# Kernel optimization log

Hardware: AMD Instinct MI355X
Metric: run time of the kernel (lower is better)

Reference implementation:

```python
"""Hybrid decoder trunk: DEPTH layers of one parallel-head-group mixer sub-layer (Hymba-style).

Each layer: h = RMSNorm(x); a single combined input projection of h is partitioned into three
head groups, each with its own SiLU gate path:
  A) LongNet-style dilated sliding-window attention, causal, (window, dilation) in
     (128,1),(512,4),(2048,16). Every A head evaluates all three patterns with the same q/k/v and
     mixes them by their softmax denominators (log-sum-exp weights). QK-norm, NoPE.
  B) Forgetting attention (FoX): causal softmax attention with logit bias c[t]-c[s],
     c = cumsum(log sigmoid(w_f.h + b_f)). QK-norm, NoPE, 128-query blocks.
  C) Gated linear attention (GLA), chunked: S_t = diag(alpha_t) S_{t-1} + k_t^T v_t,
     o_t = q_t S_t, alpha_t = sigmoid(W2 W1 h + b)^(1/16); per-head RMS output norm.
Branch outputs times SiLU(gate) are concatenated and mapped by one output projection; residual add.
Input x: (BATCH, SEQ, D_MODEL) float32. Output: (BATCH, SEQ, D_MODEL).
"""
import jax, jax.numpy as jnp
from jax import lax
import numpy as np

D_MODEL = 2048
BATCH = 1
SEQ = 8192
DEPTH = 4

HEAD_DIM = 64
MIX_WIDTH = D_MODEL
A_WIDTH = 3 * MIX_WIDTH // 8
A_HEADS = A_WIDTH // HEAD_DIM
DILATED_BRANCHES = ((128, 1), (512, 4), (2048, 16))
BAND_BLOCK = 128
B_WIDTH = MIX_WIDTH // 4
B_HEADS = B_WIDTH // HEAD_DIM
FOX_BLOCK = 128
C_VWIDTH = MIX_WIDTH - A_WIDTH - B_WIDTH
C_HEADS = 4
C_DV = C_VWIDTH // C_HEADS
C_DK = C_DV // 2
C_KWIDTH = C_HEADS * C_DK
GATE_RANK = 16
GATE_TEMP = 16.0
GLA_CHUNK = 64
RMS_EPS = 1e-6

IN_SPLITS = (A_WIDTH, A_WIDTH, A_WIDTH, A_WIDTH,
             B_WIDTH, B_WIDTH, B_WIDTH, B_WIDTH, B_HEADS,
             C_KWIDTH, C_KWIDTH, C_VWIDTH, C_VWIDTH, GATE_RANK)
IN_WIDTH = int(sum(IN_SPLITS))
SPLIT_IDX = [int(i) for i in np.cumsum(IN_SPLITS)[:-1]]


def rms_norm(x, g):
    xf = x.astype(jnp.float32)
    y = xf * lax.rsqrt(jnp.mean(xf * xf, axis=-1, keepdims=True) + RMS_EPS)
    return (y * g.astype(jnp.float32)).astype(x.dtype)


def dilated_branch(q, k, v, window, dilation):
    """Causal dilated window attention. q,k,v: [B,S,H,hd]. Query t attends to t - j*dilation,
    j = 0..window//dilation. Returns out [B,S,H,hd] f32 and log-sum-exp [B,S,H] f32."""
    bsz, s, h, hd = q.shape
    steps = window // dilation
    L = s // dilation
    nb = -(-L // BAND_BLOCK)
    lp = nb * BAND_BLOCK

    def to_blocks(t):
        t = t.reshape(bsz, L, dilation, h, hd).transpose(0, 2, 1, 3, 4)
        t = jnp.pad(t, ((0, 0), (0, 0), (0, lp - L), (0, 0), (0, 0)))
        return t.reshape(bsz, dilation, nb, BAND_BLOCK, h, hd)

    def with_prev(t):
        prev = jnp.pad(t[:, :, :-1], ((0, 0), (0, 0), (1, 0), (0, 0), (0, 0), (0, 0)))
        return jnp.concatenate([prev, t], axis=3)

    qb = to_blocks(q)
    kb = with_prev(to_blocks(k))
    vb = with_prev(to_blocks(v))
    logits = jnp.einsum('brnqhe,brnkhe->brnhqk', qb, kb,
                        preferred_element_type=jnp.float32)
    qi = BAND_BLOCK + jnp.arange(BAND_BLOCK)
    ki = jnp.arange(2 * BAND_BLOCK)
    rel = qi[:, None] - ki[None, :]
    band = (rel >= 0) & (rel <= steps)
    key_idx = jnp.arange(nb)[:, None, None] * BAND_BLOCK - BAND_BLOCK + ki[None, None, :]
    mask = band[None] & (key_idx >= 0)
    logits = jnp.where(mask[None, None, :, None], logits, -jnp.inf)
    m = jnp.max(logits, axis=-1, keepdims=True)
    p = jnp.exp(logits - m)
    den = jnp.sum(p, axis=-1)
    out = jnp.einsum('brnhqk,brnkhe->brnqhe', p, vb.astype(jnp.float32))
    out = out / jnp.swapaxes(den, -1, -2)[..., None]
    lse = m[..., 0] + jnp.log(den)
    out = out.reshape(bsz, dilation, lp, h, hd)[:, :, :L]
    out = out.transpose(0, 2, 1, 3, 4).reshape(bsz, s, h, hd)
    lse = jnp.swapaxes(lse, -1, -2).reshape(bsz, dilation, lp, h)[:, :, :L]
    lse = lse.transpose(0, 2, 1, 3).reshape(bsz, s, h)
    return out, lse


def dilated_mixture(q, k, v):
    outs, lses = [], []
    for window, dilation in DILATED_BRANCHES:
        o, l = dilated_branch(q, k, v, window, dilation)
        outs.append(o)
        lses.append(l)
    wts = jax.nn.softmax(jnp.stack(lses), axis=0)
    return jnp.einsum('nbsh,nbshe->bshe', wts, jnp.stack(outs))


def forgetting_attention(q, k, v, log_f):
    """q,k,v: [B,S,H,hd]; log_f: [B,S,H] f32. Causal softmax with bias c[t]-c[s]."""
    bsz, s, h, hd = q.shape
    nb = s // FOX_BLOCK
    c = jnp.cumsum(log_f, axis=1)
    c_keys = jnp.swapaxes(c, 1, 2)
    qb = q.reshape(bsz, nb, FOX_BLOCK, h, hd).swapaxes(0, 1)
    cb = c.reshape(bsz, nb, FOX_BLOCK, h).swapaxes(0, 1)
    kpos = jnp.arange(s)
    vf = v.astype(jnp.float32)

    def block(args):
        qi, ci, i = args
        logits = jnp.einsum('bqhe,bkhe->bhqk', qi, k, preferred_element_type=jnp.float32)
        logits = logits + jnp.swapaxes(ci, 1, 2)[..., None] - c_keys[:, :, None, :]
        qpos = i * FOX_BLOCK + jnp.arange(FOX_BLOCK)
        logits = jnp.where(kpos[None, :] <= qpos[:, None], logits, -jnp.inf)
        p = jax.nn.softmax(logits, axis=-1)
        return jnp.einsum('bhqk,bkhe->bqhe', p, vf)

    out = lax.map(block, (qb, cb, jnp.arange(nb)))
    return out.swapaxes(0, 1).reshape(bsz, s, h, hd)


def gla_chunked(q, k, v, log_a):
    """q,k: [B,S,H,dk]; v: [B,S,H,dv]; log_a: [B,S,H,dk] f32 (<= 0). Returns [B,S,H,dv] f32."""
    bsz, s, h, dk = q.shape
    dv = v.shape[-1]
    n = s // GLA_CHUNK

    def chunks(t):
        return t.astype(jnp.float32).reshape(bsz, n, GLA_CHUNK, *t.shape[2:]).swapaxes(0, 1)

    tri = jnp.tril(jnp.ones((GLA_CHUNK, GLA_CHUNK), dtype=bool))

    def step(state, inp):
        qc, kc, vc, ac = inp
        bc = jnp.cumsum(ac, axis=1)
        diff = bc[:, :, None] - bc[:, None, :]
        decay = jnp.exp(jnp.where(tri[None, :, :, None, None], diff, -jnp.inf))
        attn = jnp.einsum('bthd,bshd,btshd->bhts', qc, kc, decay)
        o = (jnp.einsum('bhts,bshv->bthv', attn, vc)
             + jnp.einsum('bthd,bhdv->bthv', qc * jnp.exp(bc), state))
        b_last = bc[:, -1]
        new_state = (state * jnp.exp(b_last)[..., None]
                     + jnp.einsum('bshd,bshv->bhdv', kc * jnp.exp(b_last[:, None] - bc), vc))
        return new_state, o

    state0 = jnp.zeros((bsz, h, dk, dv), jnp.float32)
    _, out = lax.scan(step, state0, (chunks(q), chunks(k), chunks(v), chunks(log_a)))
    return out.swapaxes(0, 1).reshape(bsz, s, h, dv)


def hybrid_layer(x, norm_g, w_in, a_q_gain, a_k_gain, b_q_gain, b_k_gain, fox_bias,
                 gla_gate_up, gla_gate_bias, gla_out_gain, w_out):
    bsz, s, _ = x.shape
    h = rms_norm(x, norm_g)
    proj = jnp.einsum('bsd,de->bse', h, w_in)
    (aq, ak, av, az, bq, bk, bv, bz, bf, cq, ck, cv, cz, cr) = jnp.split(proj, SPLIT_IDX, axis=-1)
    scale = HEAD_DIM ** -0.5

    heads_a = lambda t: t.reshape(bsz, s, A_HEADS, HEAD_DIM)
    qa = rms_norm(heads_a(aq), a_q_gain) * scale
    ka = rms_norm(heads_a(ak), a_k_gain)
    out_a = dilated_mixture(qa, ka, heads_a(av)).reshape(bsz, s, A_WIDTH)

    heads_b = lambda t: t.reshape(bsz, s, B_HEADS, HEAD_DIM)
    qb = rms_norm(heads_b(bq), b_q_gain) * scale
    kb = rms_norm(heads_b(bk), b_k_gain)
    log_f = jax.nn.log_sigmoid(bf.astype(jnp.float32) + fox_bias.astype(jnp.float32))
    out_b = forgetting_attention(qb, kb, heads_b(bv), log_f).reshape(bsz, s, B_WIDTH)

    qc = cq.reshape(bsz, s, C_HEADS, C_DK) * (C_DK ** -0.5)
    kc = ck.reshape(bsz, s, C_HEADS, C_DK)
    vc = cv.reshape(bsz, s, C_HEADS, C_DV)
    gate_logit = jnp.einsum('bsr,rk->bsk', cr, gla_gate_up) + gla_gate_bias
    log_a = (jax.nn.log_sigmoid(gate_logit.astype(jnp.float32)) / GATE_TEMP)
    log_a = log_a.reshape(bsz, s, C_HEADS, C_DK)
    out_c = rms_norm(gla_chunked(qc, kc, vc, log_a), gla_out_gain).reshape(bsz, s, C_VWIDTH)

    mixed = jnp.concatenate([
        out_a.astype(h.dtype) * jax.nn.silu(az),
        out_b.astype(h.dtype) * jax.nn.silu(bz),
        out_c.astype(h.dtype) * jax.nn.silu(cz)], axis=-1)
    return x + jnp.einsum('bse,ed->bsd', mixed, w_out)


def setup_inputs(seed: int = 0) -> dict:
    key = jax.random.key(seed)
    ks = jax.random.split(key, 13)
    nrm = jax.random.normal
    f32 = jnp.float32
    x = nrm(ks[0], (BATCH, SEQ, D_MODEL), f32)
    norm_g = 1.0 + 0.02 * nrm(ks[1], (DEPTH, D_MODEL), f32)
    w_in = nrm(ks[2], (DEPTH, D_MODEL, IN_WIDTH), f32) * D_MODEL ** -0.5
    a_q_gain = 1.0 + 0.02 * nrm(ks[3], (DEPTH, HEAD_DIM), f32)
    a_k_gain = 1.0 + 0.02 * nrm(ks[4], (DEPTH, HEAD_DIM), f32)
    b_q_gain = 1.0 + 0.02 * nrm(ks[5], (DEPTH, HEAD_DIM), f32)
    b_k_gain = 1.0 + 0.02 * nrm(ks[6], (DEPTH, HEAD_DIM), f32)
    fox_bias = (jnp.linspace(0.0, 6.0, B_HEADS, dtype=f32)[None, :]
                + 0.1 * nrm(ks[7], (DEPTH, B_HEADS), f32))
    gla_gate_up = nrm(ks[8], (DEPTH, GATE_RANK, C_KWIDTH), f32) * GATE_RANK ** -0.5
    gla_gate_bias = 0.1 * nrm(ks[9], (DEPTH, C_KWIDTH), f32)
    gla_out_gain = 1.0 + 0.02 * nrm(ks[10], (DEPTH, C_DV), f32)
    w_out = nrm(ks[11], (DEPTH, MIX_WIDTH, D_MODEL), f32) * MIX_WIDTH ** -0.5
    return {"x": x, "norm_g": norm_g, "w_in": w_in, "a_q_gain": a_q_gain,
            "a_k_gain": a_k_gain, "b_q_gain": b_q_gain, "b_k_gain": b_k_gain,
            "fox_bias": fox_bias, "gla_gate_up": gla_gate_up, "gla_gate_bias": gla_gate_bias,
            "gla_out_gain": gla_out_gain, "w_out": w_out}


def reference(x, norm_g, w_in, a_q_gain, a_k_gain, b_q_gain, b_k_gain, fox_bias,
              gla_gate_up, gla_gate_bias, gla_out_gain, w_out):
    for layer in range(DEPTH):
        x = hybrid_layer(x, norm_g[layer], w_in[layer], a_q_gain[layer], a_k_gain[layer],
                         b_q_gain[layer], b_k_gain[layer], fox_bias[layer],
                         gla_gate_up[layer], gla_gate_bias[layer], gla_out_gain[layer],
                         w_out[layer])
    return x
```

## Files before the change

### kernel.hip

```cpp
#include <hip/hip_runtime.h>
#include <hip/hip_cooperative_groups.h>
#include <cstdio>
#include <cstdint>
namespace cg = cooperative_groups;
namespace pg8 {
#define PG8_LAS __attribute__((address_space(3)))
typedef unsigned short bf16_t;
typedef short bf16x8 __attribute__((ext_vector_type(8)));
typedef float f32x4 __attribute__((ext_vector_type(4)));
typedef unsigned u32x4 __attribute__((ext_vector_type(4)));
constexpr int BM = 256, BK = 64, HALF = 128, HTB = HALF * BK * 2  , STAGE_BYTES = 8 * HTB, NXCD = 8, WGM = 8;

__host__ __device__ __forceinline__ int lds_byte(int r, int c) { const int st = (r >> 4) * 2 + (c >> 5), rr = r & 15, cc = c & 31, ob = rr * 64 + cc * 2; return st * 1024 + (ob ^ (((ob >> 9) & 1) << 5)); }
__host__ __device__ __forceinline__ void stage_rc(int b, int& R, int& C) { const int st = b / 1024, sb = b % 1024, swz = sb ^ (((sb >> 9) & 1) << 5); R = (st >> 1) * 16 + swz / 64; C = (st & 1) * 32 + (swz % 64) / 2; }
__host__ __device__ __forceinline__ int perm32(int rho) { const int n = rho >> 4, i = rho & 15; return 8 * (i >> 2) + 4 * n + (i & 3); }

struct Unit { int pm, pn; };
struct Gemm { const bf16_t* A; const bf16_t* Bt; int M, N, K; };

struct StaticOrder {
    int nM, nN, nwg, G, c;
    __host__ __device__ void init(int M, int N, int G_, int c_) { nM = M / BM; nN = N / BM; nwg = nM * nN; G = G_; c = c_; }
    __host__ __device__ bool next(int i, Unit& u) const {
        const long L = (long)i * G + c; if (L >= nwg) return false;
// ... 161 lines not shown
            PG8_BAR; PG8_WAIT_L(0); PG8_MMA(0, 1, At, B1); PG8_BAR;
            PG8_LDA(At, 0, 1); PG8_STAGE(PG8_SA(0, 0), a2, voffA);
            PG8_BAR; PG8_WAIT_L(0); PG8_MMA(1, 0, At, B0); PG8_BAR; PG8_SCHED;
            PG8_STAGE(PG8_SB(0, 1), b2 + hstep, voffB);
            PG8_WAIT_V(6); PG8_BAR; PG8_MMA(1, 1, At, B1); PG8_BAR;
            PG8_LDB(B0, 1, 0); PG8_SCHED; PG8_LDA(At, 1, 0); PG8_STAGE(PG8_SA(0, 1), a2 + hstep, voffA);
            PG8_WAIT_L(8); PG8_BAR; PG8_WAIT_L(0); PG8_MMA(0, 0, At, B0); PG8_BAR; PG8_SCHED;
            PG8_LDB(B1, 1, 1); PG8_STAGE(PG8_SB(1, 0), b3, voffB);
            PG8_BAR; PG8_WAIT_L(0); PG8_MMA(0, 1, At, B1); PG8_BAR;
            PG8_LDA(At, 1, 1); PG8_STAGE(PG8_SA(1, 0), a3, voffA);
            PG8_BAR; PG8_WAIT_L(0); PG8_MMA(1, 0, At, B0); PG8_BAR; PG8_SCHED;
            PG8_STAGE(PG8_SB(1, 1), b3 + hstep, voffB);
            PG8_WAIT_V(6); PG8_BAR; PG8_MMA(1, 1, At, B1); PG8_BAR;
            }
        }
        if constexpr (ALIGN_EPI) { if (wr == 0) PG8_BAR; }
        if constexpr (!Epi::AFTER_DRAIN) { E(acc, cur, wr, wc, fr, fq); S.done(cur); }
        if (!has_next) break;
#pragma unroll
        for (int a = 0; a < 2; ++a)
#pragma unroll
            for (int b = 0; b < 2; ++b)
#pragma unroll
                for (int m = 0; m < 4; ++m)
#pragma unroll
                    for (int n = 0; n < 2; ++n) acc[a][b][m][n] = (f32x4){0.f, 0.f, 0.f, 0.f};
        cur = nxt; cA = nA; cB = nB; ++ui;
        if constexpr (ALIGN_EPI) { if (wr == 1) PG8_BAR; }
    }
    PG8_WAIT_V(0);
    if constexpr (!ALIGN_EPI) { if (wr == 0) PG8_BAR; }
    PG8_BAR;
    if constexpr (Epi::AFTER_DRAIN) { E.fused(acc, cur, wr, wc, fr, fq, lds, wid, lane); S.done(cur); }
#undef PG8_SA
#undef PG8_SB
#undef PG8_STAGE
#undef PG8_LDA
#undef PG8_LDB
#undef PG8_MMA
#undef PG8_WAIT_V
#undef PG8_WAIT_L
#undef PG8_BAR
#undef PG8_SCHED
}
}
constexpr int SEQ = 8192, DM = 2048, NLAYER = 4, INW = 7448, NPAD = 7680, PW = pg8::PROJ_W;
constexpr int C_AQ = 0, C_AK = 768, C_AV = 1536, C_AZ = 2304, C_BQ = 3072, C_BK = 3584, C_BV = 4096, C_BZ = 4608, C_CQ = 5120, C_CK = 5504, C_CV = 5888, C_CZ = 6656;
constexpr float LOG2E = 1.4426950408889634f, QSCALE = 0.125f * 1.4426950408889634f, EPS = 1e-6f;
constexpr size_t MiB = 1u << 20;
constexpr size_t WS_CTL = 0, WS_SS = 1 * MiB, WS_WTIN = 2 * MiB, WS_WTOUT = 122 * MiB, WS_XB = 154 * MiB, WS_PROJ = 186 * MiB, WS_SMALL = 302 * MiB,
                 WS_MIXED = 304 * MiB, WS_OA = 336 * MiB, WS_LA = 372 * MiB, WS_OB = 374 * MiB, WS_LB = 438 * MiB, WS_CL = 439 * MiB, WS_BT = WS_CL + 512 * 1024,
                 WS_DS = 440 * MiB, WS_ST = 476 * MiB, WS_DEC = 494 * MiB, WS_END = 496 * MiB;
constexpr int RING_BYTES = 131072, LDS_BYTES = 147456, QSLOT_OFF = RING_BYTES + 64, MISC_OFF = RING_BYTES + 256;
constexpr int N_SCAN = 72, N_FOX = 640, N_AU = 1152, N_ITEMS = N_SCAN + N_FOX + N_AU;

typedef unsigned short bf16;
typedef short bf16x8 __attribute__((ext_vector_type(8)));
typedef short s16x4 __attribute__((ext_vector_type(4)));
typedef float f32x4 __attribute__((ext_vector_type(4)));
typedef float f32x2 __attribute__((ext_vector_type(2)));
typedef float f32x16 __attribute__((ext_vector_type(16)));
typedef unsigned u32x4 __attribute__((ext_vector_type(4)));
typedef unsigned u32x2 __attribute__((ext_vector_type(2)));
typedef __attribute__((address_space(3))) const char* lds_cptr;
#define LAS3 __attribute__((address_space(3)))

__device__ __forceinline__ float bf2f(unsigned b) { return __uint_as_float(b << 16); }
__device__ __forceinline__ unsigned pk2(float lo, float hi) { return pg8::cvt_pk_bf16(lo, hi); }
__device__ __forceinline__ float blo(unsigned w) { return __uint_as_float(w << 16); }
__device__ __forceinline__ float bhi(unsigned w) { return __uint_as_float(w & 0xffff0000u); }
__device__ __forceinline__ float logsig(float x) { return fminf(x, 0.f) - log1pf(expf(-fabsf(x))); }
__device__ __forceinline__ float silu(float x) { return x / (1.f + __expf(-x)); }
__device__ __forceinline__ s16x4 vtr(lds_cptr p) { return __builtin_bit_cast(s16x4, __builtin_amdgcn_ds_read_tr16_b64_v4i16((LAS3 s16x4*)p)); }
__device__ __forceinline__ bf16x8 frag_tr(lds_cptr img, int stride, int kbase, int m0, int lane) {
    const int i = lane & 15, g = lane >> 4;
    lds_cptr p = img + (kbase + 4 * (g >> 1) + (i >> 2)) * stride + (m0 + 16 * (g & 1) + 4 * (i & 3)) * 2;
    const s16x4 a = vtr(p), b = vtr(p + 8 * stride);
    return (bf16x8){a[0], a[1], a[2], a[3], b[0], b[1], b[2], b[3]};
}
__device__ __forceinline__ int rowidx(int reg, int hh) { return (reg & 3) + 8 * (reg >> 2) + 4 * hh; }
__device__ __forceinline__ void pack_p(const f32x16& p, bf16x8& f0, bf16x8& f1) {
    u32x4 a, b; a.x = pk2(p[0], p[1]); a.y = pk2(p[2], p[3]); a.z = pk2(p[4], p[5]); a.w = pk2(p[6], p[7]);
    b.x = pk2(p[8], p[9]); b.y = pk2(p[10], p[11]); b.z = pk2(p[12], p[13]); b.w = pk2(p[14], p[15]);
    f0 = __builtin_bit_cast(bf16x8, a); f1 = __builtin_bit_cast(bf16x8, b);
}
#define MFMA32(a, b, c) __builtin_amdgcn_mfma_f32_32x32x16_bf16((a), (b), (c), 0, 0, 0)

struct Ctx {
    const float *x, *norm_g, *w_in, *aqg, *akg, *bqg, *bkg, *fox_bias, *gate_up, *gate_bias, *out_gain, *w_out;
    float* out; unsigned char* ws;
    unsigned* ctl; unsigned long long* ss; bf16* wtin; bf16* wtout; bf16* xb; bf16* proj; float* small; bf16* mixed; bf16* oa; float* la; float* ob; float* lb; float* cl; float* bt;
    float* ds; bf16* st; float* dec;
    unsigned char* lds; int tid, lane, wave, G, bid;
};

__device__ __forceinline__ int orig_col(int np) { if (np < 5120) return np; if (np < 7424) return np + 8; if (np < 7432) return 5120 + (np - 7424); if (np < 7448) return np; return -1; }
__device__ __forceinline__ void p0_item(const float* W, int N, bf16* WT, const float* g, int mode, float* scr, int kb, int nb, int lane) {
    const int k0 = 64 * kb, n0 = 32 * nb, c4 = 4 * (lane & 7), np = n0 + c4;
    const int oc = mode ? orig_col(np) : np;
    const float cs = (mode && np >= C_CQ && np < C_CK) ? 0.10206207261596577f : 1.0f;
    f32x4 v[8];
#pragma unroll
    for (int i = 0; i < 8; ++i) { const int kk = 8 * i + (lane >> 3); v[i] = (f32x4){0.f, 0.f, 0.f, 0.f};
        if (oc >= 0) { v[i] = *(const f32x4*)(W + (size_t)(k0 + kk) * N + oc); const float sc = mode ? cs * g[k0 + kk] : 1.0f; v[i] = v[i] * sc; } }
#pragma unroll
    for (int i = 0; i < 8; ++i) { const int kk = 8 * i + (lane >> 3); float* d = scr + kk * 33 + c4; d[0] = v[i].x; d[1] = v[i].y; d[2] = v[i].z; d[3] = v[i].w; }
// ... 43 lines not shown
        if (F.tid < 256) *(f32x4*)(CR + F.tid * 4) = *(const f32x4*)(F.small + (size_t)(t0 + (F.tid >> 2)) * 32 + 8 + 4 * (F.tid & 3));
        for (int e = F.tid; e < 1536; e += 512) { const int row = e / 24, ch = e % 24;
            *(u32x4*)(VV + row * 400 + ch * 16) = *(const u32x4*)(F.proj + (size_t)(t0 + row) * PW + C_CV + h * 192 + ch * 8); }
        __syncthreads();
        const int d = F.tid % 96, tg = F.tid / 96;
        float bc[16];
        if (F.tid < 384) { float g[16];
#pragma unroll
            for (int r = 0; r < 16; ++r) g[r] = gup[r * 384 + h * 96 + d];
            const float gb = gbs[h * 96 + d]; float run = 0.f;
#pragma unroll
            for (int i = 0; i < 16; ++i) { const float* cr = CR + (16 * tg + i) * 16; float a = gb;
#pragma unroll
                for (int r4 = 0; r4 < 4; ++r4) { const f32x4 c = *(const f32x4*)(cr + 4 * r4); a += c.x * g[4 * r4] + c.y * g[4 * r4 + 1] + c.z * g[4 * r4 + 2] + c.w * g[4 * r4 + 3]; }
                const float ls = fminf(a, 0.f) - __logf(1.f + __expf(-fabsf(a)));
                run += ls * (1.f / 16.f); bc[i] = run; }
            GT[tg * 96 + d] = run; }
        __syncthreads();
        if (F.tid < 384) { const float g0 = GT[d], g1 = GT[96 + d], g2 = GT[192 + d], g3 = GT[288 + d];
            const float pre = (tg > 0 ? g0 : 0.f) + (tg > 1 ? g1 : 0.f) + (tg > 2 ? g2 : 0.f);
            const float bm = g0 + g1, bl = (g0 + g1) + (g2 + g3);
            bf16* qp = F.proj + (size_t)(t0 + 16 * tg) * PW + C_CQ + h * 96 + d; bf16* kp = F.proj + (size_t)(t0 + 16 * tg) * PW + C_CK + h * 96 + d;
            float qv[16], kv[16];
#pragma unroll
            for (int i = 0; i < 16; ++i) { qv[i] = bf2f(qp[(size_t)i * PW]); kv[i] = bf2f(kp[(size_t)i * PW]); }
#pragma unroll
            for (int i = 0; i < 16; ++i) { const float b = bc[i] + pre; const float eq = __expf(b - bm), ek = __expf(bm - b), eh = __expf(bl - b);
                qp[(size_t)i * PW] = (bf16)(pk2(qv[i] * eq, 0.f) & 0xffffu); kp[(size_t)i * PW] = (bf16)(pk2(kv[i] * ek, 0.f) & 0xffffu);
                *(bf16*)(KH + (16 * tg + i) * 208 + d * 2) = (bf16)(pk2(kv[i] * eh, 0.f) & 0xffffu); }
            if (tg == 0) { F.dec[(n * 4 + h) * 96 + d] = __expf(bl); F.dec[49152 + (n * 4 + h) * 96 + d] = __expf(bm); } }
        __syncthreads();
        for (int id = F.wave; id < 18; id += 8) { const int vt = id / 3, dt = id % 3; f32x16 acc = {};
#pragma unroll
            for (int s = 0; s < 4; ++s) { const bf16x8 a = frag_tr((lds_cptr)VV, 400, 16 * s, 32 * vt, F.lane), b = frag_tr((lds_cptr)KH, 208, 16 * s, 32 * dt, F.lane); acc = MFMA32(a, b, acc); }
            float* dst = F.ds + ((size_t)(n * 4 + h) * 192 + 32 * vt) * 96 + 32 * dt + (F.lane & 31);
#pragma unroll
            for (int r = 0; r < 16; ++r) dst[(size_t)rowidx(r, F.lane >> 5) * 96] = acc[r]; }
        __syncthreads(); } }
}
__device__ __forceinline__ float softmax_ref2(const float* gq, const float* gk) {
    float mq = 0.f, mk = 0.f;
    for (int i = 0; i < 64; ++i) { mq = fmaxf(mq, fabsf(gq[i])); mk = fmaxf(mk, fabsf(gk[i])); }
    return 8.25f * mq * mk * LOG2E;
}
__device__ __forceinline__ void scan_item(Ctx& F, int si) {
    const int p = si * 512 + F.tid, d = 2 * (p % 48), v = (p / 48) % 192, h = p / (48 * 192);
    float s0 = 0.f, s1 = 0.f;
#pragma unroll 8
    for (int n = 0; n < 128; ++n) { const size_t idx = ((size_t)(n * 4 + h) * 192 + v) * 96 + d; const int di = (n * 4 + h) * 96 + d;
        const f32x2 dd = *(const f32x2*)(F.ds + idx), a = *(const f32x2*)(F.dec + di), em = *(const f32x2*)(F.dec + 49152 + di);
        *(unsigned*)(F.st + idx) = pk2(em.x * s0, em.y * s1);
        s0 = a.x * s0 + dd.x; s1 = a.y * s1 + dd.y; }
}
template <int KSTR, int VSTR>
__device__ __forceinline__ void attn_sub(const unsigned char* Kt, const unsigned char* Vt, int key_row0, const bf16x8 (&qf)[4], f32x16 S, f32x16 (&o)[2], float& lsum, int lane,
                                         bool use_mask, int lo, int hi_) {
    const int r = lane & 31, hh = lane >> 5;
#pragma unroll
    for (int s = 0; s < 4; ++s) { const bf16x8 kf = *(const bf16x8*)(Kt + (key_row0 + r) * KSTR + (16 * s + 8 * hh) * 2); S = MFMA32(kf, qf[s], S); }
    if (use_mask) {
#pragma unroll
        for (int g = 0; g < 16; ++g) { const int k = rowidx(g, hh); if (k < lo || k > hi_) S[g] = -INFINITY; } }
    float acc = 0.f;
#pragma unroll
    for (int g = 0; g < 16; ++g) { S[g] = __builtin_amdgcn_exp2f(S[g]); acc += S[g]; }
    lsum += acc;
    bf16x8 p0, p1; pack_p(S, p0, p1);
#pragma unroll
    for (int dt = 0; dt < 2; ++dt) {
        const bf16x8 v0 = frag_tr((lds_cptr)Vt, VSTR, key_row0, 32 * dt, lane), v1 = frag_tr((lds_cptr)Vt, VSTR, key_row0 + 16, 32 * dt, lane);
        o[dt] = MFMA32(v0, p0, o[dt]); o[dt] = MFMA32(v1, p1, o[dt]); }
}
template <int NSUB, int KSTR, int VSTR>
__device__ __forceinline__ void attn_multi(const unsigned char* Kt, const unsigned char* Vt, int key_row0, const bf16x8 (&qf)[4], f32x16 (&S)[NSUB], f32x16 (&o)[2], float& lsum, int lane) {
    const int r = lane & 31, hh = lane >> 5;
#pragma unroll
    for (int s = 0; s < 4; ++s)
#pragma unroll
        for (int u = 0; u < NSUB; ++u) { const bf16x8 kf = *(const bf16x8*)(Kt + (key_row0 + 32 * u + r) * KSTR + (16 * s + 8 * hh) * 2); S[u] = MFMA32(kf, qf[s], S[u]); }
#pragma unroll
    for (int u = 0; u < NSUB; ++u) { float acc = 0.f;
#pragma unroll
        for (int g = 0; g < 16; ++g) { S[u][g] = __builtin_amdgcn_exp2f(S[u][g]); acc += S[u][g]; }
        lsum += acc;
        bf16x8 p0, p1; pack_p(S[u], p0, p1);
#pragma unroll
        for (int dt = 0; dt < 2; ++dt) {
            const bf16x8 v0 = frag_tr((lds_cptr)Vt, VSTR, key_row0 + 32 * u, 32 * dt, lane), v1 = frag_tr((lds_cptr)Vt, VSTR, key_row0 + 32 * u + 16, 32 * dt, lane);
            o[dt] = MFMA32(v0, p0, o[dt]); o[dt] = MFMA32(v1, p1, o[dt]); } }
}
__device__ __forceinline__ void fox_unit(Ctx& F, int l, int h, int qb, int seg) {
    constexpr int KS = 144, VS = 192, BUFB = 128 * KS, BUFV = 128 * VS;
    unsigned char* KT = F.lds; unsigned char* VT = F.lds + 2 * BUFB; float* CS = (float*)(F.lds + 2 * BUFB + 2 * BUFV); float* PEX = (float*)(F.lds + 2 * BUFB + 2 * BUFV + 1024);
    const int r = F.lane & 31, hh = F.lane >> 5, w = F.wave, t0 = 256 * qb, NT = 2 * qb + 2, ts = 16 * seg, te = (ts + 16 < NT) ? ts + 16 : NT;
    if (w == 0) { const float v = F.bt[F.lane * 8 + h]; float s = v;
#pragma unroll
        for (int o = 1; o < 64; o <<= 1) { const float y = __shfl_up(s, o); if (F.lane >= o) s += y; }
        PEX[F.lane] = s - v; }
    const float mb2 = softmax_ref2(F.bqg + l * 64, F.bkg + l * 64);
    __syncthreads();
    const int tq = t0 + 32 * w + r; const float pq0 = PEX[t0 >> 7];
    int kt0 = ts; { const float thr = -(26.f + 2.f * mb2 * (1.f / LOG2E)); while (kt0 < te && kt0 < 2 * qb && (pq0 - PEX[kt0 + 1]) < thr) ++kt0; kt0 = __builtin_amdgcn_readfirstlane(kt0); }
    const float ctq = ((PEX[tq >> 7] - pq0) + F.cl[tq * 8 + h]) * LOG2E - mb2;
    bf16x8 qf[4];
#pragma unroll
    for (int s = 0; s < 4; ++s) qf[s] = *(const bf16x8*)(F.proj + (size_t)tq * PW + C_BQ + h * 64 + 16 * s + 8 * hh);
    f32x16 o[2]; o[0] = f32x16{}; o[1] = f32x16{}; float lsum = 0.f;
    const int lrow = F.tid >> 3, lch = F.tid & 7;
    u32x4 kreg[2], vreg[2]; float creg = 0.f;
    if (kt0 < te) {
#pragma unroll
        for (int i = 0; i < 2; ++i) { const size_t g = (size_t)(128 * kt0 + 64 * i + lrow) * PW + h * 64 + lch * 8; kreg[i] = *(const u32x4*)(F.proj + g + C_BK); vreg[i] = *(const u32x4*)(F.proj + g + C_BV); }
        if (F.tid < 128) creg = ((PEX[kt0] - pq0) + F.cl[(128 * kt0 + F.tid) * 8 + h]) * LOG2E; }
    for (int kt = kt0; kt < te; ++kt) { const int buf = (kt - kt0) & 1;
#pragma unroll
        for (int i = 0; i < 2; ++i) { *(u32x4*)(KT + buf * BUFB + (64 * i + lrow) * KS + lch * 16) = kreg[i]; *(u32x4*)(VT + buf * BUFV + (64 * i + lrow) * VS + lch * 16) = vreg[i]; }
        if (F.tid < 128) CS[buf * 128 + F.tid] = creg;
        __syncthreads();
        if (kt + 1 < te) {
#pragma unroll
            for (int i = 0; i < 2; ++i) { const size_t g = (size_t)(128 * (kt + 1) + 64 * i + lrow) * PW + h * 64 + lch * 8; kreg[i] = *(const u32x4*)(F.proj + g + C_BK); vreg[i] = *(const u32x4*)(F.proj + g + C_BV); }
            if (F.tid < 128) creg = ((PEX[kt + 1] - pq0) + F.cl[(128 * (kt + 1) + F.tid) * 8 + h]) * LOG2E; }
        const unsigned char* Kb = KT + buf * BUFB; const unsigned char* Vb = VT + buf * BUFV; const float* Cb = CS + buf * 128;
        if (kt < 2 * qb) {
            f32x16 S[4];
#pragma unroll
            for (int u = 0; u < 4; ++u)
#pragma unroll
                for (int i = 0; i < 4; ++i) { const f32x4 c4 = *(const f32x4*)(Cb + 32 * u + 8 * i + 4 * hh); S[u][4 * i] = ctq - c4.x; S[u][4 * i + 1] = ctq - c4.y; S[u][4 * i + 2] = ctq - c4.z; S[u][4 * i + 3] = ctq - c4.w; }
            attn_multi<4, KS, VS>(Kb, Vb, 0, qf, S, o, lsum, F.lane);
        } else {
            const int qlo = t0 + 32 * w;
#pragma unroll
            for (int sub = 0; sub < 4; ++sub) { const int key0 = 128 * kt + 32 * sub;
                if (key0 <= qlo + 31) {
                    f32x16 S;
#pragma unroll
                    for (int i = 0; i < 4; ++i) { const f32x4 c4 = *(const f32x4*)(Cb + 32 * sub + 8 * i + 4 * hh); S[4 * i] = ctq - c4.x; S[4 * i + 1] = ctq - c4.y; S[4 * i + 2] = ctq - c4.z; S[4 * i + 3] = ctq - c4.w; }
                    attn_sub<KS, VS>(Kb, Vb, 32 * sub, qf, S, o, lsum, F.lane, key0 + 31 > qlo, 0, tq - key0); } }
        }
    }
    lsum += __shfl_xor(lsum, 32);
    float* ob = F.ob + ((size_t)seg * SEQ + tq) * 512 + h * 64 + 4 * hh;
#pragma unroll
    for (int dt = 0; dt < 2; ++dt)
#pragma unroll
        for (int i = 0; i < 4; ++i) *(f32x4*)(ob + 32 * dt + 8 * i) = (f32x4){o[dt][4 * i], o[dt][4 * i + 1], o[dt][4 * i + 2], o[dt][4 * i + 3]};
    if (hh == 0) F.lb[((size_t)seg * SEQ + tq) * 8 + h] = lsum;
    __syncthreads();
}
__device__ __forceinline__ void a_unit(Ctx& F, int l, int a, int n, int rres, int b2) {
    constexpr int KS = 144, VS = 192;
    unsigned char* KA = F.lds; unsigned char* VA = F.lds + 384 * KS;
    const int r = F.lane & 31, hh = F.lane >> 5, w = F.wave, d = (n == 0) ? 1 : (n == 1) ? 4 : 16, i0 = 256 * b2;
    for (int e = F.tid; e < 3072; e += 512) { const int j = e >> 3, ch = e & 7, idx = i0 - 128 + j; u32x4 kv = {0u, 0u, 0u, 0u}, vv = {0u, 0u, 0u, 0u};
        if (idx >= 0) { const size_t g = (size_t)(rres + d * idx) * PW + a * 64 + ch * 8; kv = *(const u32x4*)(F.proj + g + C_AK); vv = *(const u32x4*)(F.proj + g + C_AV); }
        *(u32x4*)(KA + j * KS + ch * 16) = kv; *(u32x4*)(VA + j * VS + ch * 16) = vv; }
    const int tokq = rres + d * (i0 + 32 * w + r);
    bf16x8 qf[4];
#pragma unroll
    for (int s = 0; s < 4; ++s) qf[s] = *(const bf16x8*)(F.proj + (size_t)tokq * PW + C_AQ + a * 64 + 16 * s + 8 * hh);
    const float mb2 = softmax_ref2(F.aqg + l * 64, F.akg + l * 64);
    __syncthreads();
    f32x16 o[2]; o[0] = f32x16{}; o[1] = f32x16{}; float lsum = 0.f;
    const int qj = 32 * w + r + 128;
    if (i0 != 0) {
        { f32x16 S;
#pragma unroll
          for (int g = 0; g < 16; ++g) S[g] = -mb2;
          attn_sub<KS, VS>(KA, VA, 32 * w, qf, S, o, lsum, F.lane, true, qj - 128 - 32 * w, 31); }
        { f32x16 S[3];
#pragma unroll
          for (int u = 0; u < 3; ++u)
#pragma unroll
              for (int g = 0; g < 16; ++g) S[u][g] = -mb2;
          attn_multi<3, KS, VS>(KA, VA, 32 * (w + 1), qf, S, o, lsum, F.lane); }
        { f32x16 S;
#pragma unroll
          for (int g = 0; g < 16; ++g) S[g] = -mb2;
          attn_sub<KS, VS>(KA, VA, 32 * (w + 4), qf, S, o, lsum, F.lane, true, 0, qj - 32 * (w + 4)); }
    } else
    for (int jt = w; jt < w + 5; ++jt) { const int j0 = 32 * jt;
        if (j0 + 31 < 128) continue;
        f32x16 S;
#pragma unroll
        for (int g = 0; g < 16; ++g) S[g] = -mb2;
        int lo = qj - 128 - j0; const int hi_ = qj - j0; if (128 - j0 > lo) lo = 128 - j0;
        attn_sub<KS, VS>(KA, VA, j0, qf, S, o, lsum, F.lane, true, lo, hi_); }
    lsum += __shfl_xor(lsum, 32);
    bf16* oa = F.oa + ((size_t)n * SEQ + tokq) * 768 + a * 64 + 4 * hh;
#pragma unroll
    for (int dt = 0; dt < 2; ++dt)
#pragma unroll
        for (int i = 0; i < 4; ++i) { u32x2 wv; wv.x = pk2(o[dt][4 * i], o[dt][4 * i + 1]); wv.y = pk2(o[dt][4 * i + 2], o[dt][4 * i + 3]); *(u32x2*)(oa + 32 * dt + 8 * i) = wv; }
    if (hh == 0) F.la[((size_t)n * SEQ + tokq) * 12 + a] = lsum;
    __syncthreads();
}
__device__ __forceinline__ void phase3(Ctx& F, int l) {
    volatile unsigned* slot = (volatile unsigned*)(F.lds + QSLOT_OFF);
    for (;;) {
        if (F.tid == 0) *slot = atomicAdd(F.ctl + l, 1u);
        __syncthreads();
        const int item = __builtin_amdgcn_readfirstlane((int)*slot);
        __syncthreads();
        if (item >= N_ITEMS) break;
        if (item < N_SCAN) scan_item(F, item);
        else if (item < N_SCAN + N_FOX) { int f = item - N_SCAN, ns, qhi;
            if (f < 256) { ns = 4; qhi = 31; } else if (f < 448) { f -= 256; ns = 3; qhi = 23; } else if (f < 576) { f -= 448; ns = 2; qhi = 15; } else { f -= 576; ns = 1; qhi = 7; }
            const int per = ns * 8, qb = qhi - f / per, rem = f % per;
            fox_unit(F, l, rem & 7, qb, rem >> 3); }
        else { const int au = item - N_SCAN - N_FOX, n = au / 384, rest = au % 384, a = rest >> 5, u = rest & 31;
            const int per = (n == 0) ? 32 : (n == 1) ? 8 : 2;
            a_unit(F, l, a, n, u / per, u % per); }
    }
}
__device__ __forceinline__ void phase4(Ctx& F, int l) {
    unsigned char* VV = F.lds;
    float* SSQ = (float*)(F.lds + 51200);
    const int r = F.lane & 31, hh = F.lane >> 5, w = F.wave, ui = w >> 2, th = (w >> 1) & 1, vh = w & 1;
    const float* gain = F.out_gain + l * 192;
    for (int pu = F.bid; pu < 256; pu += F.G) {
        for (int e = F.tid; e < 3072; e += 512) { const int uu = e / 1536, e2 = e % 1536, row = e2 / 24, ch = e2 % 24, u = 2 * pu + uu, h = u & 3, n = u >> 2;
            *(u32x4*)(VV + uu * 25600 + row * 400 + ch * 16) = *(const u32x4*)(F.proj + (size_t)(n * 64 + row) * PW + C_CV + h * 192 + ch * 8); }
        __syncthreads();
        const int u = 2 * pu + ui, h = u & 3, n = u >> 2, t0 = n * 64, tq = th * 32 + r;
        bf16x8 qf[6];
#pragma unroll
        for (int kd = 0; kd < 6; ++kd) qf[kd] = *(const bf16x8*)(F.proj + (size_t)(t0 + tq) * PW + C_CQ + h * 96 + 16 * kd + 8 * hh);
        bf16x8 pf[2][2];
#pragma unroll
        for (int si = 0; si < 2; ++si) if (si <= th) { f32x16 X = {};
#pragma unroll
            for (int kd = 0; kd < 6; ++kd) { const bf16x8 kf = *(const bf16x8*)(F.proj + (size_t)(t0 + 32 * si + r) * PW + C_CK + h * 96 + 16 * kd + 8 * hh); X = MFMA32(kf, qf[kd], X); }
            if (si == th) {
#pragma unroll
                for (int g = 0; g < 16; ++g) if (rowidx(g, hh) > r) X[g] = 0.f; }
            pack_p(X, pf[si][0], pf[si][1]); }
        f32x16 O[3]; float sq = 0.f;
#pragma unroll
        for (int vt = 0; vt < 3; ++vt) { const int vtile = vh * 3 + vt; f32x16 acc = {};
#pragma unroll
            for (int si = 0; si < 2; ++si) if (si <= th) {
#pragma unroll
                for (int s2 = 0; s2 < 2; ++s2) { const bf16x8 vf = frag_tr((lds_cptr)(VV + ui * 25600), 400, 32 * si + 16 * s2, 32 * vtile, F.lane); acc = MFMA32(vf, pf[si][s2], acc); } }
#pragma unroll
            for (int kd = 0; kd < 6; ++kd) { const bf16x8 sf = *(const bf16x8*)(F.st + ((size_t)(n * 4 + h) * 192 + 32 * vtile + r) * 96 + 16 * kd + 8 * hh); acc = MFMA32(sf, qf[kd], acc); }
#pragma unroll
            for (int g = 0; g < 16; ++g) sq += acc[g] * acc[g];
            O[vt] = acc; }
        sq += __shfl_xor(sq, 32);
        if (hh == 0) SSQ[(ui * 2 + vh) * 64 + tq] = sq;
        __syncthreads();
        const float rs = rsqrtf((SSQ[(ui * 2) * 64 + tq] + SSQ[(ui * 2 + 1) * 64 + tq]) * (1.f / 192.f) + EPS);
#pragma unroll
        for (int vt = 0; vt < 3; ++vt)
#pragma unroll
            for (int i = 0; i < 4; ++i) { const int v = 32 * (vh * 3 + vt) + 8 * i + 4 * hh;
                const u32x2 zw = *(const u32x2*)(F.proj + (size_t)(t0 + tq) * PW + C_CZ + h * 192 + v); const f32x4 gg = *(const f32x4*)(gain + v);
                const float y0 = O[vt][4 * i] * rs * gg.x * silu(blo(zw.x)), y1 = O[vt][4 * i + 1] * rs * gg.y * silu(bhi(zw.x)), y2 = O[vt][4 * i + 2] * rs * gg.z * silu(blo(zw.y)), y3 = O[vt][4 * i + 3] * rs * gg.w * silu(bhi(zw.y));
                u32x2 ov; ov.x = pk2(y0, y1); ov.y = pk2(y2, y3); *(u32x2*)(F.mixed + (size_t)(t0 + tq) * DM + 1280 + h * 192 + v) = ov; }
        __syncthreads();
    }
    const int NT = F.G * 512, gt = F.bid * 512 + F.tid;
    for (int idx = gt; idx < SEQ * 96; idx += NT) { const int t = idx / 96, c = (idx % 96) * 8, a = c >> 6;
        float o[8] = {0.f, 0.f, 0.f, 0.f, 0.f, 0.f, 0.f, 0.f}; float lsum = 0.f;
#pragma unroll
        for (int n = 0; n < 3; ++n) { const u32x4 wv = *(const u32x4*)(F.oa + ((size_t)n * SEQ + t) * 768 + c); lsum += F.la[((size_t)n * SEQ + t) * 12 + a];
            o[0] += blo(wv.x); o[1] += bhi(wv.x); o[2] += blo(wv.y); o[3] += bhi(wv.y); o[4] += blo(wv.z); o[5] += bhi(wv.z); o[6] += blo(wv.w); o[7] += bhi(wv.w); }
        const float il = 1.f / lsum; const u32x4 zw = *(const u32x4*)(F.proj + (size_t)t * PW + C_AZ + c);
        u32x4 ov; ov.x = pk2(o[0] * il * silu(blo(zw.x)), o[1] * il * silu(bhi(zw.x))); ov.y = pk2(o[2] * il * silu(blo(zw.y)), o[3] * il * silu(bhi(zw.y)));
        ov.z = pk2(o[4] * il * silu(blo(zw.z)), o[5] * il * silu(bhi(zw.z))); ov.w = pk2(o[6] * il * silu(blo(zw.w)), o[7] * il * silu(bhi(zw.w)));
        *(u32x4*)(F.mixed + (size_t)t * DM + c) = ov; }
    for (int idx = gt; idx < SEQ * 64; idx += NT) { const int t = idx / 64, c = (idx % 64) * 8, h = c >> 6, nseg = (t >> 11) + 1;
        f32x4 o0 = {0.f, 0.f, 0.f, 0.f}, o1 = {0.f, 0.f, 0.f, 0.f}; float lsum = 0.f;
        for (int s = 0; s < nseg; ++s) { const float* p = F.ob + ((size_t)s * SEQ + t) * 512 + c; o0 += *(const f32x4*)p; o1 += *(const f32x4*)(p + 4); lsum += F.lb[((size_t)s * SEQ + t) * 8 + h]; }
        const float il = 1.f / lsum; const u32x4 zw = *(const u32x4*)(F.proj + (size_t)t * PW + C_BZ + c);
        u32x4 ov; ov.x = pk2(o0.x * il * silu(blo(zw.x)), o0.y * il * silu(bhi(zw.x))); ov.y = pk2(o0.z * il * silu(blo(zw.y)), o0.w * il * silu(bhi(zw.y)));
        ov.z = pk2(o1.x * il * silu(blo(zw.z)), o1.y * il * silu(bhi(zw.z))); ov.w = pk2(o1.z * il * silu(blo(zw.w)), o1.w * il * silu(bhi(zw.w)));
        *(u32x4*)(F.mixed + (size_t)t * DM + 768 + c) = ov; }
}

#define LAS __attribute__((address_space(3)))
#define XB_TMO      128
#define XB_XCNT(j)  (256  + 64 * (j))
#define XB_XSUB(j)  (1280 + 64 * (j))
#define XB_XGEN(j)  (2304 + 64 * (j))
#define XB_TOP      3328
#define XB_TOPGEN   3392
#define XCD_BAR_WORDS 3456
#define XB_SPIN_CAP (1u << 18)

__device__ __forceinline__ unsigned xb_ld(unsigned* p)              { return __hip_atomic_load(p, __ATOMIC_RELAXED, __HIP_MEMORY_SCOPE_AGENT); }
__device__ __forceinline__ unsigned xb_add(unsigned* p, unsigned v) { return __hip_atomic_fetch_add(p, v, __ATOMIC_RELAXED, __HIP_MEMORY_SCOPE_AGENT); }
__device__ __forceinline__ unsigned xb_xcc_id() { return (unsigned)__builtin_amdgcn_s_getreg((3 << 11) | 20) & 0xFu; }
#define XB_SPIN(cond, bar) do { unsigned _sp = 0; while (cond) { __builtin_amdgcn_s_sleep(1); \
    if ((++_sp & 255u) == 0u) { if (xb_ld(&(bar)[XB_TMO])) break; if (_sp > XB_SPIN_CAP) { atomicAdd(&(bar)[XB_TMO], 1u); break; } } } } while (0)

struct XcdBarrier {
    unsigned* bar; unsigned x;
    volatile LAS unsigned* st;
};

__device__ __forceinline__ XcdBarrier xcd_barrier_post(unsigned* bar, volatile LAS unsigned* st) {
    XcdBarrier b; b.bar = bar; b.x = xb_xcc_id(); b.st = st;
    if (threadIdx.x == 0) (void)xb_add(&bar[XB_XCNT(b.x)], 1u);
    return b;
}
__device__ __forceinline__ void xcd_barrier_complete(unsigned* bar, unsigned x, unsigned& nloc, unsigned& nx) {
    const unsigned G = gridDim.x * gridDim.y * gridDim.z;
    unsigned sum, cnt, mine, sp = 0u;
    for (;;) {
        sum = 0u; cnt = 0u; mine = 0u;
#pragma unroll
        for (unsigned j = 0; j < 16; ++j) { const unsigned c = xb_ld(&bar[XB_XCNT(j)]); sum += c; cnt += (c > 0u) ? 1u : 0u; mine = (j == x) ? c : mine; }
        if (sum == G) break;
        __builtin_amdgcn_s_sleep(1);
        if ((++sp & 255u) == 0u) { if (xb_ld(&bar[XB_TMO])) break; if (sp > XB_SPIN_CAP) { atomicAdd(&bar[XB_TMO], 1u); break; } }
    }
    nloc = mine > 0u ? mine : 1u; nx = cnt > 0u ? cnt : 1u;
}

__device__ __forceinline__ void xcd_barrier(const XcdBarrier& b) {
    asm volatile("s_waitcnt vmcnt(0)" ::: "memory");
    __syncthreads();
    if (threadIdx.x == 0) {
        unsigned* bar = b.bar;
// ... 94 lines not shown
```

Measured before the change: 2.313 ms.

## Precompute FoX skip tables per phase, skip dead key segments, prefetch K/V fragments

```diff
diff --git a/kernel.hip b/kernel.hip
--- a/kernel.hip
+++ b/kernel.hip
@@ -237,6 +237,7 @@
                  WS_MIXED = 304 * MiB, WS_OA = 336 * MiB, WS_LA = 372 * MiB, WS_OB = 374 * MiB, WS_LB = 438 * MiB, WS_CL = 439 * MiB, WS_BT = WS_CL + 512 * 1024,
                  WS_DS = 440 * MiB, WS_ST = 476 * MiB, WS_DEC = 494 * MiB, WS_END = 496 * MiB;
 constexpr int RING_BYTES = 131072, LDS_BYTES = 147456, QSLOT_OFF = RING_BYTES + 64, MISC_OFF = RING_BYTES + 256;
+constexpr int P3_EXT = RING_BYTES + 1024;
 constexpr int N_SCAN = 72, N_FOX = 640, N_AU = 1152, N_ITEMS = N_SCAN + N_FOX + N_AU;
 
 typedef unsigned short bf16;
@@ -386,12 +387,21 @@
         *(unsigned*)(F.st + idx) = pk2(em.x * s0, em.y * s1);
         s0 = a.x * s0 + dd.x; s1 = a.y * s1 + dd.y; }
 }
+#define PIN4(a, b, c, d) asm volatile("" : "+v"(a), "+v"(b), "+v"(c), "+v"(d))
+#define SBAR0() __builtin_amdgcn_sched_barrier(0)
 template <int KSTR, int VSTR>
 __device__ __forceinline__ void attn_sub(const unsigned char* Kt, const unsigned char* Vt, int key_row0, const bf16x8 (&qf)[4], f32x16 S, f32x16 (&o)[2], float& lsum, int lane,
                                          bool use_mask, int lo, int hi_) {
     const int r = lane & 31, hh = lane >> 5;
-#pragma unroll
-    for (int s = 0; s < 4; ++s) { const bf16x8 kf = *(const bf16x8*)(Kt + (key_row0 + r) * KSTR + (16 * s + 8 * hh) * 2); S = MFMA32(kf, qf[s], S); }
+    bf16x8 kf[4];
+#pragma unroll
+    for (int s = 0; s < 4; ++s) kf[s] = *(const bf16x8*)(Kt + (key_row0 + r) * KSTR + (16 * s + 8 * hh) * 2);
+    bf16x8 vf[2][2];
+#pragma unroll
+    for (int dt = 0; dt < 2; ++dt) { vf[dt][0] = frag_tr((lds_cptr)Vt, VSTR, key_row0, 32 * dt, lane); vf[dt][1] = frag_tr((lds_cptr)Vt, VSTR, key_row0 + 16, 32 * dt, lane); }
+    PIN4(kf[0], kf[1], kf[2], kf[3]);
+#pragma unroll
+    for (int s = 0; s < 4; ++s) S = MFMA32(kf[s], qf[s], S);
     if (use_mask) {
 #pragma unroll
         for (int g = 0; g < 16; ++g) { const int k = rowidx(g, hh); if (k < lo || k > hi_) S[g] = -INFINITY; } }
@@ -400,41 +410,50 @@
     for (int g = 0; g < 16; ++g) { S[g] = __builtin_amdgcn_exp2f(S[g]); acc += S[g]; }
     lsum += acc;
     bf16x8 p0, p1; pack_p(S, p0, p1);
-#pragma unroll
-    for (int dt = 0; dt < 2; ++dt) {
-        const bf16x8 v0 = frag_tr((lds_cptr)Vt, VSTR, key_row0, 32 * dt, lane), v1 = frag_tr((lds_cptr)Vt, VSTR, key_row0 + 16, 32 * dt, lane);
-        o[dt] = MFMA32(v0, p0, o[dt]); o[dt] = MFMA32(v1, p1, o[dt]); }
+    PIN4(vf[0][0], vf[0][1], vf[1][0], vf[1][1]);
+#pragma unroll
+    for (int dt = 0; dt < 2; ++dt) { o[dt] = MFMA32(vf[dt][0], p0, o[dt]); o[dt] = MFMA32(vf[dt][1], p1, o[dt]); }
 }
 template <int NSUB, int KSTR, int VSTR>
 __device__ __forceinline__ void attn_multi(const unsigned char* Kt, const unsigned char* Vt, int key_row0, const bf16x8 (&qf)[4], f32x16 (&S)[NSUB], f32x16 (&o)[2], float& lsum, int lane) {
     const int r = lane & 31, hh = lane >> 5;
+    bf16x8 kf[NSUB][4];
+#pragma unroll
+    for (int u = 0; u < NSUB; ++u)
+#pragma unroll
+        for (int s = 0; s < 4; ++s) kf[u][s] = *(const bf16x8*)(Kt + (key_row0 + 32 * u + r) * KSTR + (16 * s + 8 * hh) * 2);
+#pragma unroll
+    for (int u = 0; u < NSUB; ++u) PIN4(kf[u][0], kf[u][1], kf[u][2], kf[u][3]);
 #pragma unroll
     for (int s = 0; s < 4; ++s)
 #pragma unroll
-        for (int u = 0; u < NSUB; ++u) { const bf16x8 kf = *(const bf16x8*)(Kt + (key_row0 + 32 * u + r) * KSTR + (16 * s + 8 * hh) * 2); S[u] = MFMA32(kf, qf[s], S[u]); }
-#pragma unroll
-    for (int u = 0; u < NSUB; ++u) { float acc = 0.f;
+        for (int u = 0; u < NSUB; ++u) S[u] = MFMA32(kf[u][s], qf[s], S[u]);
+#pragma unroll
+    for (int u = 0; u < NSUB; ++u) {
+        bf16x8 vf[2][2];
+#pragma unroll
+        for (int dt = 0; dt < 2; ++dt) { vf[dt][0] = frag_tr((lds_cptr)Vt, VSTR, key_row0 + 32 * u, 32 * dt, lane); vf[dt][1] = frag_tr((lds_cptr)Vt, VSTR, key_row0 + 32 * u + 16, 32 * dt, lane); }
+        SBAR0();
+        float acc = 0.f;
 #pragma unroll
         for (int g = 0; g < 16; ++g) { S[u][g] = __builtin_amdgcn_exp2f(S[u][g]); acc += S[u][g]; }
         lsum += acc;
         bf16x8 p0, p1; pack_p(S[u], p0, p1);
-#pragma unroll
-        for (int dt = 0; dt < 2; ++dt) {
-            const bf16x8 v0 = frag_tr((lds_cptr)Vt, VSTR, key_row0 + 32 * u, 32 * dt, lane), v1 = frag_tr((lds_cptr)Vt, VSTR, key_row0 + 32 * u + 16, 32 * dt, lane);
-            o[dt] = MFMA32(v0, p0, o[dt]); o[dt] = MFMA32(v1, p1, o[dt]); } }
+        PIN4(vf[0][0], vf[0][1], vf[1][0], vf[1][1]);
+#pragma unroll
+        for (int dt = 0; dt < 2; ++dt) { o[dt] = MFMA32(vf[dt][0], p0, o[dt]); o[dt] = MFMA32(vf[dt][1], p1, o[dt]); } }
 }
 __device__ __forceinline__ void fox_unit(Ctx& F, int l, int h, int qb, int seg) {
     constexpr int KS = 144, VS = 192, BUFB = 128 * KS, BUFV = 128 * VS;
-    unsigned char* KT = F.lds; unsigned char* VT = F.lds + 2 * BUFB; float* CS = (float*)(F.lds + 2 * BUFB + 2 * BUFV); float* PEX = (float*)(F.lds + 2 * BUFB + 2 * BUFV + 1024);
-    const int r = F.lane & 31, hh = F.lane >> 5, w = F.wave, t0 = 256 * qb, NT = 2 * qb + 2, ts = 16 * seg, te = (ts + 16 < NT) ? ts + 16 : NT;
-    if (w == 0) { const float v = F.bt[F.lane * 8 + h]; float s = v;
-#pragma unroll
-        for (int o = 1; o < 64; o <<= 1) { const float y = __shfl_up(s, o); if (F.lane >= o) s += y; }
-        PEX[F.lane] = s - v; }
-    const float mb2 = softmax_ref2(F.bqg + l * 64, F.bkg + l * 64);
-    __syncthreads();
+    unsigned char* KT = F.lds; unsigned char* VT = F.lds + 2 * BUFB; float* CS = (float*)(F.lds + 2 * BUFB + 2 * BUFV);
+    const float* PEX = (const float*)(F.lds + P3_EXT) + h * 64;
+    const int r = F.lane & 31, hh = F.lane >> 5, w = F.wave, t0 = 256 * qb, NT = 2 * qb + 2;
+    const int kfirst = __builtin_amdgcn_readfirstlane(((const int*)(F.lds + P3_EXT + 2048))[h * 32 + qb]);
+    const int nuse = (NT - kfirst + 15) >> 4;
+    if (seg >= nuse) return;
+    const int kt0 = kfirst + 16 * seg, te = (kt0 + 16 < NT) ? kt0 + 16 : NT;
+    const float mb2 = ((const float*)(F.lds + P3_EXT + 3072))[1];
     const int tq = t0 + 32 * w + r; const float pq0 = PEX[t0 >> 7];
-    int kt0 = ts; { const float thr = -(26.f + 2.f * mb2 * (1.f / LOG2E)); while (kt0 < te && kt0 < 2 * qb && (pq0 - PEX[kt0 + 1]) < thr) ++kt0; kt0 = __builtin_amdgcn_readfirstlane(kt0); }
     const float ctq = ((PEX[tq >> 7] - pq0) + F.cl[tq * 8 + h]) * LOG2E - mb2;
     bf16x8 qf[4];
 #pragma unroll
@@ -457,12 +476,18 @@
             if (F.tid < 128) creg = ((PEX[kt + 1] - pq0) + F.cl[(128 * (kt + 1) + F.tid) * 8 + h]) * LOG2E; }
         const unsigned char* Kb = KT + buf * BUFB; const unsigned char* Vb = VT + buf * BUFV; const float* Cb = CS + buf * 128;
         if (kt < 2 * qb) {
-            f32x16 S[4];
-#pragma unroll
-            for (int u = 0; u < 4; ++u)
-#pragma unroll
-                for (int i = 0; i < 4; ++i) { const f32x4 c4 = *(const f32x4*)(Cb + 32 * u + 8 * i + 4 * hh); S[u][4 * i] = ctq - c4.x; S[u][4 * i + 1] = ctq - c4.y; S[u][4 * i + 2] = ctq - c4.z; S[u][4 * i + 3] = ctq - c4.w; }
-            attn_multi<4, KS, VS>(Kb, Vb, 0, qf, S, o, lsum, F.lane);
+#pragma unroll
+            for (int hf = 0; hf < 2; ++hf) { f32x16 S[2]; f32x4 c4[2][4];
+#pragma unroll
+                for (int u = 0; u < 2; ++u)
+#pragma unroll
+                    for (int i = 0; i < 4; ++i) c4[u][i] = *(const f32x4*)(Cb + 64 * hf + 32 * u + 8 * i + 4 * hh);
+                PIN4(c4[0][0], c4[0][1], c4[0][2], c4[0][3]); PIN4(c4[1][0], c4[1][1], c4[1][2], c4[1][3]);
+#pragma unroll
+                for (int u = 0; u < 2; ++u)
+#pragma unroll
+                    for (int i = 0; i < 4; ++i) { S[u][4 * i] = ctq - c4[u][i].x; S[u][4 * i + 1] = ctq - c4[u][i].y; S[u][4 * i + 2] = ctq - c4[u][i].z; S[u][4 * i + 3] = ctq - c4[u][i].w; }
+                attn_multi<2, KS, VS>(Kb, Vb, 64 * hf, qf, S, o, lsum, F.lane); }
         } else {
             const int qlo = t0 + 32 * w;
 #pragma unroll
@@ -494,7 +519,7 @@
     bf16x8 qf[4];
 #pragma unroll
     for (int s = 0; s < 4; ++s) qf[s] = *(const bf16x8*)(F.proj + (size_t)tokq * PW + C_AQ + a * 64 + 16 * s + 8 * hh);
-    const float mb2 = softmax_ref2(F.aqg + l * 64, F.akg + l * 64);
+    const float mb2 = ((const float*)(F.lds + P3_EXT + 3072))[0];
     __syncthreads();
     f32x16 o[2]; o[0] = f32x16{}; o[1] = f32x16{}; float lsum = 0.f;
     const int qj = 32 * w + r + 128;
@@ -532,6 +557,17 @@
 }
 __device__ __forceinline__ void phase3(Ctx& F, int l) {
     volatile unsigned* slot = (volatile unsigned*)(F.lds + QSLOT_OFF);
+    { float* PEXA = (float*)(F.lds + P3_EXT); int* KFT = (int*)(F.lds + P3_EXT + 2048); float* MB = (float*)(F.lds + P3_EXT + 3072);
+      { const float v = F.bt[F.lane * 8 + F.wave]; float sc = v;
+#pragma unroll
+        for (int o = 1; o < 64; o <<= 1) { const float y = __shfl_up(sc, o); if (F.lane >= o) sc += y; }
+        PEXA[F.wave * 64 + F.lane] = sc - v; }
+      if (F.tid == 0) { MB[0] = softmax_ref2(F.aqg + l * 64, F.akg + l * 64); MB[1] = softmax_ref2(F.bqg + l * 64, F.bkg + l * 64); }
+      __syncthreads();
+      if (F.tid < 256) { const int h = F.tid >> 5, qb = F.tid & 31; const float thr = -(26.f + 2.f * MB[1] * (1.f / LOG2E)), pq0 = PEXA[h * 64 + 2 * qb];
+          int kt = 0; while (kt < 2 * qb && (pq0 - PEXA[h * 64 + kt + 1]) < thr) ++kt;
+          KFT[F.tid] = kt; if (F.bid == 0) F.ctl[8192 + F.tid] = (unsigned)kt; }
+      __syncthreads(); }
     for (;;) {
         if (F.tid == 0) *slot = atomicAdd(F.ctl + l, 1u);
         __syncthreads();
@@ -605,7 +641,7 @@
         u32x4 ov; ov.x = pk2(o[0] * il * silu(blo(zw.x)), o[1] * il * silu(bhi(zw.x))); ov.y = pk2(o[2] * il * silu(blo(zw.y)), o[3] * il * silu(bhi(zw.y)));
         ov.z = pk2(o[4] * il * silu(blo(zw.z)), o[5] * il * silu(bhi(zw.z))); ov.w = pk2(o[6] * il * silu(blo(zw.w)), o[7] * il * silu(bhi(zw.w)));
         *(u32x4*)(F.mixed + (size_t)t * DM + c) = ov; }
-    for (int idx = gt; idx < SEQ * 64; idx += NT) { const int t = idx / 64, c = (idx % 64) * 8, h = c >> 6, nseg = (t >> 11) + 1;
+    for (int idx = gt; idx < SEQ * 64; idx += NT) { const int t = idx / 64, c = (idx % 64) * 8, h = c >> 6, nseg = (2 * (t >> 8) + 2 - (int)F.ctl[8192 + h * 32 + (t >> 8)] + 15) >> 4;
         f32x4 o0 = {0.f, 0.f, 0.f, 0.f}, o1 = {0.f, 0.f, 0.f, 0.f}; float lsum = 0.f;
         for (int s = 0; s < nseg; ++s) { const float* p = F.ob + ((size_t)s * SEQ + t) * 512 + c; o0 += *(const f32x4*)p; o1 += *(const f32x4*)(p + 4); lsum += F.lb[((size_t)s * SEQ + t) * 8 + h]; }
         const float il = 1.f / lsum; const u32x4 zw = *(const u32x4*)(F.proj + (size_t)t * PW + C_BZ + c);
```

Result: faster. 2.215 ms (-4.2%).
